# Optimization experiments

Hardware: AMD Instinct MI355X
Metric: run time of the kernel (lower is better)

Reference implementation:

```python
"""Two-layer hybrid decoder trunk with adaLN conditioning.

Layer 0 (even): one combined input projection feeds two parallel head groups:
  A = short gated convolution  y_a = Bg * conv3(Cg * xa)   (8 channel groups x 128)
  B = chunked causal spatial-gating MLP  y_b = u * (tril(W_s) norm(v) + b)  (8 head groups x 128, chunks of 128)
  each branch is multiplied by its own SiLU gate path, then concatenated -> one output projection.
Layer 1 (odd): stick-breaking attention (16 heads x 64, QK-norm, no positional encoding,
  strictly causal), multiplied by a SiLU gate path -> output projection.
Every layer: x += gate(c) * mixer(RMSNorm(x) * (1 + scale(c)) + shift(c)).

Inputs:  x (BATCH, SEQ, D_MODEL) f32, c (BATCH, D_MODEL) f32, plus weights.
Output:  (BATCH, SEQ, D_MODEL).
"""
import jax, jax.numpy as jnp
from jax import lax

D_MODEL = 1024
BATCH = 2
SEQ = 8192
DEPTH = 2

D_A = D_MODEL
CONV_W = 3
D_B = D_MODEL
DH_B = 128
G_B = D_B // DH_B
CHUNK = 128
D_C = D_MODEL
DH_C = 64
H_C = D_C // DH_C
QBLK = 128

IN_AB = 4 * D_A + 3 * D_B
IN_C = 4 * D_C
N_EVEN = (DEPTH + 1) // 2
N_ODD = DEPTH // 2
EPS = 1e-6


def rms_norm(x, g):
    xf = x.astype(jnp.float32)
    y = xf * lax.rsqrt(jnp.mean(xf * xf, axis=-1, keepdims=True) + EPS)
    return (y * g.astype(jnp.float32)).astype(x.dtype)


def conv_sgmlp_mixer(h, w_in, conv_w, sg_norm, sg_w, sg_b, w_out):
    """Parallel head groups A (short gated conv) and B (chunked spatial gating)."""
    bsz, s, _ = h.shape
    proj = h @ w_in
    cuts = [D_A, 2 * D_A, 3 * D_A, 4 * D_A, 4 * D_A + D_B, 4 * D_A + 2 * D_B]
    a_b, a_c, a_x, a_z, b_u, b_v, b_z = jnp.split(proj, cuts, axis=-1)
    conv = lax.conv_general_dilated(
        a_c * a_x, conv_w[:, None, :].astype(h.dtype), window_strides=(1,),
        padding=[(CONV_W - 1, 0)], dimension_numbers=('NWC', 'WIO', 'NWC'),
        feature_group_count=D_A)
    y_a = a_b * conv * jax.nn.silu(a_z)
    nc = s // CHUNK
    v = rms_norm(b_v.reshape(bsz, nc, CHUNK, G_B, DH_B), sg_norm)
    mask = jnp.tril(jnp.ones((CHUNK, CHUNK), dtype=bool))
    w_s = jnp.where(mask[None], sg_w, 0.0)
    sgate = jnp.einsum('gts,bcsgd->bctgd', w_s, v) + sg_b.T[:, :, None]
    y_b = b_u * sgate.reshape(bsz, s, D_B) * jax.nn.silu(b_z)
    return jnp.concatenate([y_a, y_b], axis=-1) @ w_out


def stick_breaking_attention(q, k, v):
    """q, k, v: (B, S, H, dh). A[t,s] = beta_ts * prod_{s<j<t}(1 - beta_tj), s < t."""
    bsz, s, h, dh = q.shape
    nb = s // QBLK
    qf = q.astype(jnp.float32) * (dh ** -0.5)
    kf = k.astype(jnp.float32)
    vf = v.astype(jnp.float32)
    q_blocks = qf.reshape(bsz, nb, QBLK, h, dh).transpose(1, 0, 2, 3, 4)
    key_pos = jnp.arange(s)

    def block(args):
        qb, i = args
        qpos = i * QBLK + jnp.arange(QBLK)
        z = jnp.einsum('bthd,bshd->bhts', qb, kf)
        causal = key_pos[None, :] < qpos[:, None]
        log_beta = jax.nn.log_sigmoid(z)
        log_1mb = jnp.where(causal, log_beta - z, 0.0)
        suffix = lax.cumsum(log_1mb, axis=3, reverse=True) - log_1mb
        w = jnp.where(causal, jnp.exp(log_beta + suffix), 0.0)
        return jnp.einsum('bhts,bshd->bthd', w, vf)

    out = lax.map(block, (q_blocks, jnp.arange(nb)))
    return out.transpose(1, 0, 2, 3, 4).reshape(bsz, s, h, dh).astype(q.dtype)


def stick_breaking_mixer(h, w_in, q_norm, k_norm, w_out):
    bsz, s, _ = h.shape
    q, k, v, z = jnp.split(h @ w_in, 4, axis=-1)
    q = rms_norm(q.reshape(bsz, s, H_C, DH_C), q_norm)
    k = rms_norm(k.reshape(bsz, s, H_C, DH_C), k_norm)
    v = v.reshape(bsz, s, H_C, DH_C)
    o = stick_breaking_attention(q, k, v).reshape(bsz, s, D_C)
    return (o * jax.nn.silu(z)) @ w_out


def setup_inputs(seed: int = 0) -> dict:
    key = jax.random.key(seed)
    ks = jax.random.split(key, 16)

    def nrm(k, shape, scale):
        return jax.random.normal(k, shape, jnp.float32) * scale

    return {
        "x": nrm(ks[0], (BATCH, SEQ, D_MODEL), 1.0),
        "c": nrm(ks[1], (BATCH, D_MODEL), 1.0),
        "ln_g": 1.0 + nrm(ks[2], (DEPTH, D_MODEL), 0.1),
        "ada_w": nrm(ks[3], (DEPTH, D_MODEL, 3 * D_MODEL), D_MODEL ** -0.5),
        "ada_b": nrm(ks[4], (DEPTH, 3 * D_MODEL), 0.1),
        "w_in_ab": nrm(ks[5], (N_EVEN, D_MODEL, IN_AB), D_MODEL ** -0.5),
        "conv_w": nrm(ks[6], (N_EVEN, CONV_W, D_A), CONV_W ** -0.5),
        "sg_norm": 1.0 + nrm(ks[7], (N_EVEN, G_B, DH_B), 0.1),
        "sg_w": nrm(ks[8], (N_EVEN, G_B, CHUNK, CHUNK), CHUNK ** -0.5),
        "sg_b": 1.0 + nrm(ks[9], (N_EVEN, G_B, CHUNK), 0.1),
        "w_out_ab": nrm(ks[10], (N_EVEN, D_A + D_B, D_MODEL), (D_A + D_B) ** -0.5),
        "w_in_c": nrm(ks[11], (N_ODD, D_MODEL, IN_C), D_MODEL ** -0.5),
        "q_norm": 1.0 + nrm(ks[12], (N_ODD, DH_C), 0.1),
        "k_norm": 1.0 + nrm(ks[13], (N_ODD, DH_C), 0.1),
        "w_out_c": nrm(ks[14], (N_ODD, D_C, D_MODEL), D_C ** -0.5),
    }


def reference(x, c, ln_g, ada_w, ada_b, w_in_ab, conv_w, sg_norm, sg_w, sg_b,
              w_out_ab, w_in_c, q_norm, k_norm, w_out_c):
    c_act = jax.nn.silu(c)
    for l in range(DEPTH):
        mod = c_act @ ada_w[l] + ada_b[l]
        shift, scale, gate = jnp.split(mod, 3, axis=-1)
        h = rms_norm(x, ln_g[l]) * (1.0 + scale[:, None, :]) + shift[:, None, :]
        i = l // 2
        if l % 2 == 0:
            out = conv_sgmlp_mixer(h, w_in_ab[i], conv_w[i], sg_norm[i], sg_w[i],
                                   sg_b[i], w_out_ab[i])
        else:
            out = stick_breaking_mixer(h, w_in_c[i], q_norm[i], k_norm[i], w_out_c[i])
        x = x + gate[:, None, :] * out
    return x
```

## Files before the change

kernel.hip:

```cpp
#include <hip/hip_runtime.h>
#include <hip/hip_cooperative_groups.h>
#include <cstdio>
#include <cstdint>
namespace cg = cooperative_groups;

#ifndef MK_MULTI
#define MK_MULTI 0
#endif

#define LAS __attribute__((address_space(3)))
typedef unsigned short bf16_t;
typedef short bf16x8 __attribute__((ext_vector_type(8)));
typedef float f32x4 __attribute__((ext_vector_type(4)));
typedef float f32x16 __attribute__((ext_vector_type(16)));
typedef unsigned u32x4 __attribute__((ext_vector_type(4)));
typedef unsigned u32x2 __attribute__((ext_vector_type(2)));

constexpr int BATCH = 2, SEQ = 8192, D = 1024, M = BATCH * SEQ;
constexpr int IN_AB = 7168, IN_C = 4096;
constexpr float EPS = 1e-6f;
constexpr int NWAVES = 8, NTHR = 512;
constexpr float LOG2E = 1.4426950408889634f;

constexpr size_t MiB = 1u << 20;
// ... 69 lines not shown
        __builtin_amdgcn_global_load_lds((const unsigned*)((const char*)(gbase) + (voff)[_i]), (LAS unsigned*)(lds + (bufoff) + ldsw + _i * 8192), 16, 0, 0); } while (0)
#define PG8_LDA(dst, b, h) do { _Pragma("unroll") for (int m = 0; m < 4; ++m) _Pragma("unroll") for (int k = 0; k < 2; ++k) dst[m][k] = *(const LAS bf16x8*)(lds + PG8_SA(b, h) + aoff + m * 2048 + k * 1024); } while (0)
#define PG8_LDB(dst, b, h) do { _Pragma("unroll") for (int n = 0; n < 2; ++n) _Pragma("unroll") for (int k = 0; k < 2; ++k) dst[n][k] = *(const LAS bf16x8*)(lds + PG8_SB(b, h) + boff + n * 2048 + k * 1024); } while (0)
#define PG8_MMA(ai, bj, At, Bt) do { __builtin_amdgcn_s_setprio(1); _Pragma("unroll") for (int m = 0; m < 4; ++m) _Pragma("unroll") for (int n = 0; n < 2; ++n) _Pragma("unroll") for (int k = 0; k < 2; ++k) \
        acc[ai][bj][m][n] = __builtin_amdgcn_mfma_f32_16x16x32_bf16(Bt[n][k], At[m][k], acc[ai][bj][m][n], 0, 0, 0); __builtin_amdgcn_s_setprio(0); } while (0)
#define PG8_WAIT_V(n) asm volatile("s_waitcnt vmcnt(" #n ")" ::: "memory")
#define PG8_WAIT_L(n) asm volatile("s_waitcnt lgkmcnt(" #n ")" ::: "memory")
#define PG8_BAR __builtin_amdgcn_s_barrier()
#define PG8_SCHED __builtin_amdgcn_sched_barrier(0)
    Unit cur, nxt; int ui = 0;
    if (!S.next(0, cur)) return;
    f32x4 acc[2][2][4][2];
#pragma unroll
    for (int a = 0; a < 2; ++a)
#pragma unroll
        for (int b = 0; b < 2; ++b)
#pragma unroll
            for (int m = 0; m < 4; ++m)
#pragma unroll
                for (int n = 0; n < 2; ++n) acc[a][b][m][n] = (f32x4){0.f, 0.f, 0.f, 0.f};
    bf16x8 At[4][2], B0[2][2], B1[2][2];
    const char* cA = S.baseA(cur); const char* cB = S.baseB(cur);
    if constexpr (SP2) {
        PG8_STAGE(PG8_SB(0, 0), cB, voffB); PG8_STAGE(PG8_SB(0, 1), cB + hstep, voffB); PG8_STAGE(PG8_SA(0, 0), cA, voffA); PG8_STAGE(PG8_SA(0, 1), cA + hstep, voffA);
        if (wr == 1) PG8_BAR;
        PG8_WAIT_V(2); PG8_BAR;
        PG8_STAGE(PG8_SB(1, 0), cB + kstep, voffB); PG8_STAGE(PG8_SA(1, 0), cA + kstep, voffA); PG8_STAGE(PG8_SB(1, 1), cB + hstep + kstep, voffB);
        PG8_WAIT_V(6); PG8_BAR;
    } else {
        PG8_STAGE(PG8_SB(0, 0), cB, voffB); PG8_STAGE(PG8_SA(0, 0), cA, voffA); PG8_STAGE(PG8_SB(0, 1), cB + hstep, voffB); PG8_STAGE(PG8_SA(0, 1), cA + hstep, voffA);
        if (wr == 1) PG8_BAR;
        PG8_WAIT_V(4); PG8_BAR;
        PG8_STAGE(PG8_SB(1, 0), cB + kstep, voffB); PG8_STAGE(PG8_SA(1, 0), cA + kstep, voffA); PG8_STAGE(PG8_SB(1, 1), cB + hstep + kstep, voffB);
        PG8_WAIT_V(6); PG8_BAR;
    }
    for (;;) {
        const bool has_next = S.next(ui + 1, nxt);
        const char* nA = has_next ? S.baseA(nxt) : cA; const char* nB = has_next ? S.baseB(nxt) : cB;
        for (int t = 0; t < nt; t += 2) {
            const bool last = (t == nt - 2);
            const char* a1 = cA + (size_t)(t + 1) * kstep;
            const char* a2 = last ? nA : cA + (size_t)(t + 2) * kstep; const char* b2 = last ? nB : cB + (size_t)(t + 2) * kstep;
            const char* a3 = a2 + kstep; const char* b3 = b2 + kstep;
            if constexpr (SP2) {
            PG8_LDB(B0, 0, 0); PG8_LDB(B1, 0, 1); PG8_SCHED; PG8_LDA(At, 0, 0); PG8_STAGE(PG8_SA(1, 1), a1 + hstep, voffA);
            PG8_WAIT_V(8); PG8_WAIT_L(0); PG8_BAR; PG8_MMA(0, 0, At, B0); PG8_MMA(0, 1, At, B1); PG8_BAR; PG8_SCHED;
            PG8_LDA(At, 0, 1); PG8_STAGE(PG8_SB(0, 0), b2, voffB); PG8_STAGE(PG8_SB(0, 1), b2 + hstep, voffB); PG8_STAGE(PG8_SA(0, 0), a2, voffA);
            PG8_WAIT_V(8); PG8_WAIT_L(0); PG8_BAR; PG8_MMA(1, 0, At, B0); PG8_MMA(1, 1, At, B1); PG8_BAR; PG8_SCHED;
            PG8_LDB(B0, 1, 0); PG8_LDB(B1, 1, 1); PG8_SCHED; PG8_LDA(At, 1, 0); PG8_STAGE(PG8_SA(0, 1), a2 + hstep, voffA);
            PG8_WAIT_V(8); PG8_WAIT_L(0); PG8_BAR; PG8_MMA(0, 0, At, B0); PG8_MMA(0, 1, At, B1); PG8_BAR; PG8_SCHED;
            PG8_LDA(At, 1, 1); PG8_STAGE(PG8_SB(1, 0), b3, voffB); PG8_STAGE(PG8_SB(1, 1), b3 + hstep, voffB); PG8_STAGE(PG8_SA(1, 0), a3, voffA);
            PG8_WAIT_V(8); PG8_WAIT_L(0); PG8_BAR; PG8_MMA(1, 0, At, B0); PG8_MMA(1, 1, At, B1); PG8_BAR; PG8_SCHED;
            } else {
            PG8_LDB(B0, 0, 0); PG8_SCHED; PG8_LDA(At, 0, 0); PG8_STAGE(PG8_SA(1, 1), a1 + hstep, voffA);
            PG8_WAIT_L(8); PG8_BAR; PG8_WAIT_L(0); PG8_MMA(0, 0, At, B0); PG8_BAR; PG8_SCHED;
            PG8_LDB(B1, 0, 1); PG8_STAGE(PG8_SB(0, 0), b2, voffB);
            PG8_BAR; PG8_WAIT_L(0); PG8_MMA(0, 1, At, B1); PG8_BAR;
            PG8_LDA(At, 0, 1); PG8_STAGE(PG8_SA(0, 0), a2, voffA);
            PG8_BAR; PG8_WAIT_L(0); PG8_MMA(1, 0, At, B0); PG8_BAR; PG8_SCHED;
            PG8_STAGE(PG8_SB(0, 1), b2 + hstep, voffB);
            PG8_WAIT_V(6); PG8_BAR; PG8_MMA(1, 1, At, B1); PG8_BAR;
            PG8_LDB(B0, 1, 0); PG8_SCHED; PG8_LDA(At, 1, 0); PG8_STAGE(PG8_SA(0, 1), a2 + hstep, voffA);
            PG8_WAIT_L(8); PG8_BAR; PG8_WAIT_L(0); PG8_MMA(0, 0, At, B0); PG8_BAR; PG8_SCHED;
            PG8_LDB(B1, 1, 1); PG8_STAGE(PG8_SB(1, 0), b3, voffB);
            PG8_BAR; PG8_WAIT_L(0); PG8_MMA(0, 1, At, B1); PG8_BAR;
            PG8_LDA(At, 1, 1); PG8_STAGE(PG8_SA(1, 0), a3, voffA);
            PG8_BAR; PG8_WAIT_L(0); PG8_MMA(1, 0, At, B0); PG8_BAR; PG8_SCHED;
            PG8_STAGE(PG8_SB(1, 1), b3 + hstep, voffB);
            PG8_WAIT_V(6); PG8_BAR; PG8_MMA(1, 1, At, B1); PG8_BAR;
            }
        }
        if constexpr (ALIGN_EPI) { if (wr == 0) PG8_BAR; }
        E(acc, cur, wr, wc, fr, fq);
        if (!has_next) break;
#pragma unroll
        for (int a = 0; a < 2; ++a)
#pragma unroll
            for (int b = 0; b < 2; ++b)
#pragma unroll
                for (int m = 0; m < 4; ++m)
#pragma unroll
                    for (int n = 0; n < 2; ++n) acc[a][b][m][n] = (f32x4){0.f, 0.f, 0.f, 0.f};
        cur = nxt; cA = nA; cB = nB; ++ui;
        if constexpr (ALIGN_EPI) { if (wr == 1) PG8_BAR; }
    }
    PG8_WAIT_V(0);
    if constexpr (!ALIGN_EPI) { if (wr == 0) PG8_BAR; }
    PG8_BAR;
#undef PG8_SA
#undef PG8_SB
#undef PG8_STAGE
#undef PG8_LDA
#undef PG8_LDB
#undef PG8_MMA
#undef PG8_WAIT_V
#undef PG8_WAIT_L
#undef PG8_BAR
#undef PG8_SCHED
}

struct EpiP1 {
    static constexpr bool PERM = true;
    bf16_t* U;
    __device__ __forceinline__ void operator()(const f32x4 (&acc)[2][2][4][2], const Unit& u, int wr, int wc, int fr, int fq) const {
        const int row0 = u.pm * BM + wr * 64 + fr;
        bf16_t* O = U + (size_t)(u.pn >> 3) * ((size_t)M * D);
        if (u.pn < 24) {
            const bool act = u.pn >= 8;
            const int col0 = (u.pn & 7) * 128 + wc * 32 + 8 * fq;
#pragma unroll
            for (int ai = 0; ai < 2; ++ai)
#pragma unroll
                for (int m = 0; m < 4; ++m) { bf16_t* rowp = O + (size_t)(row0 + ai * HALF + m * 16) * D + col0;
                    f32x4 a0 = acc[ai][0][m][0], a1 = acc[ai][0][m][1], b0 = acc[ai][1][m][0], b1 = acc[ai][1][m][1];
                    if (act) {
#pragma unroll
                        for (int j = 0; j < 4; ++j) { b0[j] = silu_f(b0[j]); b1[j] = silu_f(b1[j]); } }
                    a0 = a0 * b0; a1 = a1 * b1;
                    u32x4 w; w.x = cvt_pk_bf16(a0[0], a0[1]); w.y = cvt_pk_bf16(a0[2], a0[3]); w.z = cvt_pk_bf16(a1[0], a1[1]); w.w = cvt_pk_bf16(a1[2], a1[3]);
                    *(u32x4*)rowp = w; }
        } else {
            const int col0 = (u.pn - 24) * 256 + wc * 32 + 8 * fq;
#pragma unroll
            for (int ai = 0; ai < 2; ++ai)
#pragma unroll
                for (int m = 0; m < 4; ++m) { bf16_t* rowp = O + (size_t)(row0 + ai * HALF + m * 16) * D + col0;
#pragma unroll
                    for (int bj = 0; bj < 2; ++bj) { const f32x4 v0 = acc[ai][bj][m][0], v1 = acc[ai][bj][m][1];
                        u32x4 w; w.x = cvt_pk_bf16(v0[0], v0[1]); w.y = cvt_pk_bf16(v0[2], v0[3]); w.z = cvt_pk_bf16(v1[0], v1[1]); w.w = cvt_pk_bf16(v1[2], v1[3]);
                        *(u32x4*)(rowp + bj * HALF) = w; } }
        }
    }
};
struct EpiP5 {
    static constexpr bool PERM = true;
    bf16_t *Q, *VT; const float *qn, *kn;
    const float* ssq; const float* sw;
    __device__ __forceinline__ float rstd_of(int token, int part  ) const { const f32x4 p = *(const f32x4*)(ssq + (size_t)token * 16 + 4 * part); return (p[0] + p[1]) + (p[2] + p[3]); }
    __device__ __forceinline__ void operator()(const f32x4 (&acc)[2][2][4][2], const Unit& u, int wr, int wc, int fr, int fq) const {
        const int row0 = u.pm * BM + wr * 64 + fr;
        if (u.sel == 1) {
            const int col0 = u.pn * BM + wc * 32 + 8 * fq, bt = (u.pn * BM) / SEQ;
            float mine; { const int k = fr, tok = col0 + (k >> 3) * HALF + ((k >> 2) & 1) * 4 + (k & 3);
                const float t = (rstd_of(tok, 0) + rstd_of(tok, 1)) + (rstd_of(tok, 2) + rstd_of(tok, 3)); mine = __builtin_amdgcn_rsqf(t * (1.0f / D) + EPS); }
            f32x4 rs[2][2];
#pragma unroll
            for (int k = 0; k < 16; ++k) rs[k >> 3][(k >> 2) & 1][k & 3] = __shfl(mine, (fq << 4) | k);
#pragma unroll
            for (int ai = 0; ai < 2; ++ai)
#pragma unroll
                for (int m = 0; m < 4; ++m) { const int hd = row0 + ai * HALF + m * 16; const float swv = sw[bt * 4096 + 2048 + hd]; bf16_t* rowp = VT + (size_t)hd * M + col0;
#pragma unroll
                    for (int bj = 0; bj < 2; ++bj) { const f32x4 v0 = acc[ai][bj][m][0] * rs[bj][0] + swv, v1 = acc[ai][bj][m][1] * rs[bj][1] + swv;
                        u32x4 w; w.x = cvt_pk_bf16(v0[0], v0[1]); w.y = cvt_pk_bf16(v0[2], v0[3]); w.z = cvt_pk_bf16(v1[0], v1[1]); w.w = cvt_pk_bf16(v1[2], v1[3]);
                        *(u32x4*)(rowp + bj * HALF) = w; } }
            return;
        }
        const int bt = (u.pm * BM) / SEQ;
        float rs[2][4];
#pragma unroll
        for (int ai = 0; ai < 2; ++ai)
#pragma unroll
            for (int m = 0; m < 4; ++m) { float t = rstd_of(row0 + ai * HALF + m * 16, fq); t += __shfl_xor(t, 16); t += __shfl_xor(t, 32); rs[ai][m] = __builtin_amdgcn_rsqf(t * (1.0f / D) + EPS); }
        if (u.pn >= 8) {
            const int col0 = (u.pn - 8) * BM + wc * 32 + 8 * fq;
            f32x4 s4[2][2];
#pragma unroll
            for (int bj = 0; bj < 2; ++bj)
#pragma unroll
                for (int n = 0; n < 2; ++n) s4[bj][n] = *(const f32x4*)(sw + bt * 4096 + 3072 + col0 + bj * HALF + 4 * n);
#pragma unroll
            for (int ai = 0; ai < 2; ++ai)
#pragma unroll
                for (int m = 0; m < 4; ++m) { bf16_t* rowp = Q + 2 * (size_t)M * D + (size_t)(row0 + ai * HALF + m * 16) * D + col0;
#pragma unroll
                    for (int bj = 0; bj < 2; ++bj) { f32x4 v0 = acc[ai][bj][m][0] * rs[ai][m] + s4[bj][0], v1 = acc[ai][bj][m][1] * rs[ai][m] + s4[bj][1];
#pragma unroll
                        for (int j = 0; j < 4; ++j) { v0[j] = silu_f(v0[j]); v1[j] = silu_f(v1[j]); }
                        u32x4 w; w.x = cvt_pk_bf16(v0[0], v0[1]); w.y = cvt_pk_bf16(v0[2], v0[3]); w.z = cvt_pk_bf16(v1[0], v1[1]); w.w = cvt_pk_bf16(v1[2], v1[3]);
                        *(u32x4*)(rowp + bj * HALF) = w; } }
        } else {
            const bool isq = u.pn < 4; bf16_t* O = Q + (size_t)(u.pn >> 2) * ((size_t)M * D); const float* nw = qn; if (!isq) nw = kn; const float sc = isq ? (LOG2E * 0.125f) : 1.0f;
            const int col0 = (u.pn & 3) * BM + 64 * wc + 8 * fq;
            f32x4 w4[2][2], s4[2][2];
#pragma unroll
            for (int bj = 0; bj < 2; ++bj)
#pragma unroll
                for (int n = 0; n < 2; ++n) { w4[bj][n] = *(const f32x4*)(nw + 32 * bj + 8 * fq + 4 * n); s4[bj][n] = *(const f32x4*)(sw + bt * 4096 + (u.pn >> 2) * 1024 + col0 + 32 * bj + 4 * n); }
#pragma unroll
            for (int ai = 0; ai < 2; ++ai)
#pragma unroll
                for (int m = 0; m < 4; ++m) {
                    f32x4 v[2][2]; float ss = 0.f;
#pragma unroll
                    for (int bj = 0; bj < 2; ++bj)
#pragma unroll
                        for (int n = 0; n < 2; ++n) { v[bj][n] = acc[ai][bj][m][n] * rs[ai][m] + s4[bj][n]; const f32x4 t = v[bj][n]; ss += (t[0] * t[0] + t[1] * t[1]) + (t[2] * t[2] + t[3] * t[3]); }
                    ss += __shfl_xor(ss, 16); ss += __shfl_xor(ss, 32);
                    const float rq = __builtin_amdgcn_rsqf(ss * (1.0f / 64.0f) + EPS) * sc;
                    bf16_t* rowp = O + (size_t)(row0 + ai * HALF + m * 16) * D + col0;
#pragma unroll
                    for (int bj = 0; bj < 2; ++bj) { const f32x4 v0 = v[bj][0] * rq * w4[bj][0], v1 = v[bj][1] * rq * w4[bj][1];
                        u32x4 w; w.x = cvt_pk_bf16(v0[0], v0[1]); w.y = cvt_pk_bf16(v0[2], v0[3]); w.z = cvt_pk_bf16(v1[0], v1[1]); w.w = cvt_pk_bf16(v1[2], v1[3]);
                        *(u32x4*)(rowp + 32 * bj) = w; } }
        }
    }
};
template <bool STATS> struct EpiRes {
    static constexpr bool PERM = true;
    const void* base; void* out; const float* gate; const float* lng; const float* scale; bf16_t* xm; float* ssq;
    __device__ __forceinline__ void operator()(const f32x4 (&acc)[2][2][4][2], const Unit& u, int wr, int wc, int fr, int fq) const {
        const int row0 = u.pm * BM + wr * 64 + fr, col0 = u.pn * BM + wc * 32 + 8 * fq, bt = (u.pm * BM) / SEQ;
        f32x4 gv[2][2], mv[2][2];
#pragma unroll
        for (int bj = 0; bj < 2; ++bj)
#pragma unroll
            for (int n = 0; n < 2; ++n) { gv[bj][n] = *(const f32x4*)(gate + bt * 3072 + col0 + bj * HALF + 4 * n);
                if (STATS) mv[bj][n] = *(const f32x4*)(lng + col0 + bj * HALF + 4 * n) * (*(const f32x4*)(scale + bt * 3072 + col0 + bj * HALF + 4 * n) + 1.0f); }
        constexpr int MB = STATS ? 2 : 4;
#pragma unroll
        for (int ai = 0; ai < 2; ++ai)
#pragma unroll
        for (int mb = 0; mb < 4; mb += MB) {
            f32x4 bf[MB][2][2]; u32x4 bh[MB][2];
#pragma unroll
            for (int mm = 0; mm < MB; ++mm) { const size_t off = (size_t)(row0 + ai * HALF + (mb + mm) * 16) * D + col0;
#pragma unroll
                for (int bj = 0; bj < 2; ++bj) {
                    if (STATS) { bf[mm][bj][0] = *(const f32x4*)((const float*)base + off + bj * HALF); bf[mm][bj][1] = *(const f32x4*)((const float*)base + off + bj * HALF + 4); }
                    else bh[mm][bj] = *(const u32x4*)((const bf16_t*)base + off + bj * HALF); } }
#pragma unroll
            for (int mm = 0; mm < MB; ++mm) { const int m = mb + mm; const int row = row0 + ai * HALF + m * 16; const size_t off = (size_t)row * D + col0; float ss = 0.f;
#pragma unroll
                for (int bj = 0; bj < 2; ++bj) { f32x4 b0, b1;
                    if (STATS) { b0 = bf[mm][bj][0]; b1 = bf[mm][bj][1]; }
                    else { const u32x4 t = bh[mm][bj]; b0 = (f32x4){bf_lo(t.x), bf_hi(t.x), bf_lo(t.y), bf_hi(t.y)}; b1 = (f32x4){bf_lo(t.z), bf_hi(t.z), bf_lo(t.w), bf_hi(t.w)}; }
                    const f32x4 o0 = b0 + gv[bj][0] * acc[ai][bj][m][0], o1 = b1 + gv[bj][1] * acc[ai][bj][m][1];
                    if (STATS) { u32x4 w; w.x = cvt_pk_bf16(o0[0], o0[1]); w.y = cvt_pk_bf16(o0[2], o0[3]); w.z = cvt_pk_bf16(o1[0], o1[1]); w.w = cvt_pk_bf16(o1[2], o1[3]);
                        *(u32x4*)((bf16_t*)out + off + bj * HALF) = w;
                        ss += (o0[0] * o0[0] + o0[1] * o0[1]) + (o0[2] * o0[2] + o0[3] * o0[3]) + (o1[0] * o1[0] + o1[1] * o1[1]) + (o1[2] * o1[2] + o1[3] * o1[3]);
                        const f32x4 x0 = o0 * mv[bj][0], x1 = o1 * mv[bj][1];
                        u32x4 w2; w2.x = cvt_pk_bf16(x0[0], x0[1]); w2.y = cvt_pk_bf16(x0[2], x0[3]); w2.z = cvt_pk_bf16(x1[0], x1[1]); w2.w = cvt_pk_bf16(x1[2], x1[3]);
                        *(u32x4*)(xm + off + bj * HALF) = w2; }
                    else { *(f32x4*)((float*)out + off + bj * HALF) = o0; *(f32x4*)((float*)out + off + bj * HALF + 4) = o1; } }
                if (STATS) { ss += __shfl_xor(ss, 16); ss += __shfl_xor(ss, 32); if (fq == 0) ssq[(size_t)row * 16 + u.pn * 4 + wc] = ss; } }
        }
    }
};
}

#define XB_TMO      128
#define XB_XCNT(j)  (256  + 64 * (j))
#define XB_XSUB(j)  (1280 + 64 * (j))
#define XB_XGEN(j)  (2304 + 64 * (j))
#define XB_TOP      3328
#define XB_TOPGEN   3392
#define XCD_BAR_WORDS 3456
#define XB_SPIN_CAP (1u << 18)
__device__ __forceinline__ unsigned xb_ld(unsigned* p)              { return __hip_atomic_load(p, __ATOMIC_RELAXED, __HIP_MEMORY_SCOPE_AGENT); }
__device__ __forceinline__ unsigned xb_add(unsigned* p, unsigned v) { return __hip_atomic_fetch_add(p, v, __ATOMIC_RELAXED, __HIP_MEMORY_SCOPE_AGENT); }
__device__ __forceinline__ unsigned xb_xcc_id() { return (unsigned)__builtin_amdgcn_s_getreg((3 << 11) | 20) & 0xFu; }
#define XB_SPIN(cond, bar) do { unsigned _sp = 0; while (cond) { __builtin_amdgcn_s_sleep(1); \
    if ((++_sp & 255u) == 0u) { if (xb_ld(&(bar)[XB_TMO])) break; if (_sp > XB_SPIN_CAP) { atomicAdd(&(bar)[XB_TMO], 1u); break; } } } } while (0)
struct XcdBarrier { unsigned* bar; unsigned x; volatile LAS unsigned* st; };
__device__ __forceinline__ XcdBarrier xcd_barrier_post(unsigned* bar, volatile LAS unsigned* st) {
    XcdBarrier b; b.bar = bar; b.x = xb_xcc_id(); b.st = st;
    if (threadIdx.x == 0) (void)xb_add(&bar[XB_XCNT(b.x)], 1u);
    return b;
}
__device__ __forceinline__ void xcd_barrier_complete(unsigned* bar, unsigned x, unsigned& nloc, unsigned& nx) {
    const unsigned G = gridDim.x * gridDim.y * gridDim.z;
    unsigned sum, cnt, mine, sp = 0u;
    for (;;) {
        sum = 0u; cnt = 0u; mine = 0u;
#pragma unroll
        for (unsigned j = 0; j < 16; ++j) { const unsigned c = xb_ld(&bar[XB_XCNT(j)]); sum += c; cnt += (c > 0u) ? 1u : 0u; mine = (j == x) ? c : mine; }
        if (sum == G) break;
        __builtin_amdgcn_s_sleep(1);
        if ((++sp & 255u) == 0u) { if (xb_ld(&bar[XB_TMO])) break; if (sp > XB_SPIN_CAP) { atomicAdd(&bar[XB_TMO], 1u); break; } }
    }
    nloc = mine > 0u ? mine : 1u; nx = cnt > 0u ? cnt : 1u;
}
__device__ __forceinline__ void xcd_barrier(const XcdBarrier& b) {
    asm volatile("s_waitcnt vmcnt(0)" ::: "memory");
    __syncthreads();
    if (threadIdx.x == 0) {
        unsigned* bar = b.bar;
        __builtin_amdgcn_s_waitcnt(0);
        unsigned nloc = b.st[0], nx = b.st[1];
        if (nloc == 0u) { xcd_barrier_complete(bar, b.x, nloc, nx); b.st[0] = nloc; b.st[1] = nx; }
        const unsigned old = xb_add(&bar[XB_XSUB(b.x)], 1u);
        const unsigned gen = old / nloc;
        if (old + 1u == (gen + 1u) * nloc) {
            __builtin_amdgcn_fence(__ATOMIC_RELEASE, "agent");
            asm volatile("s_waitcnt vmcnt(0)" ::: "memory");
            const unsigned og = xb_add(&bar[XB_TOP], 1u);
            const unsigned tg = og / nx;
            if (og + 1u == (tg + 1u) * nx) xb_add(&bar[XB_TOPGEN], 1u);
            else XB_SPIN(xb_ld(&bar[XB_TOPGEN]) == tg, bar);
            __builtin_amdgcn_fence(__ATOMIC_ACQUIRE, "agent");
            xb_add(&bar[XB_XGEN(b.x)], 1u);
            asm volatile("s_waitcnt vmcnt(0)" ::: "memory");
        } else {
            XB_SPIN(xb_ld(&bar[XB_XGEN(b.x)]) == gen, bar);
            __builtin_amdgcn_fence(__ATOMIC_ACQUIRE, "agent");
            asm volatile("s_waitcnt vmcnt(0)" ::: "memory");
        }
    }
    __syncthreads();
}

struct Args {
    const float *x, *c, *ln_g, *ada_w, *ada_b, *w_in_ab, *conv_w, *sg_norm, *sg_w, *sg_b, *w_out_ab, *w_in_c, *q_norm, *k_norm, *w_out_c;
    float* out; unsigned char* ws; int ph_lo, ph_hi;
};

__device__ __forceinline__ int ab_row(int c) {
    const int seg = c >> 10, cc = c & 1023, t = cc >> 7, r = cc & 127;
    switch (seg) {
        case 1: return 256 * t + r;
        case 2: return 256 * t + 128 + r;
        case 0: return 256 * (8 + t) + r;
        case 3: return 256 * (8 + t) + 128 + r;
        case 4: return 256 * (16 + t) + r;
        case 6: return 256 * (16 + t) + 128 + r;
        default: return 256 * 24 + cc;
    }
}
__device__ __forceinline__ int c_row(int c) {
    const int seg = c >> 10, cc = c & 1023;
    if (seg == 2) return 3072 + cc;
    if (seg == 3) return 2048 + cc;
    const int tile = cc >> 8, ct = cc & 255, hh = ct >> 6, bj = (ct >> 5) & 1, i = ct & 31;
    return seg * 1024 + tile * 256 + 128 * bj + 32 * hh + i;
}
template <int MODE>
__device__ __forceinline__ void p0_transpose_item(const float* W, int K, int N, bf16_t* WT, LAS float* scr, int item, int lane) {
    const int nblk = N / 32, kb = item / nblk, nb = item % nblk, k0 = 64 * kb, n0 = 32 * nb;
    const int rb = MODE == 1 ? ab_row(n0) : (MODE == 2 ? c_row(n0) : n0);
#pragma unroll 8
    for (int i = 0; i < 32; ++i) { const int kk = 2 * i + (lane >> 5); scr[kk * 33 + (lane & 31)] = W[(size_t)(k0 + kk) * N + n0 + (lane & 31)]; }
    asm volatile("s_waitcnt lgkmcnt(0)" ::: "memory");
    const int c = lane & 7;
#pragma unroll
    for (int j = 0; j < 4; ++j) { const int n = (lane >> 3) + 8 * j; const LAS float* s = scr + (8 * c) * 33 + n;
        u32x4 o; o.x = cvt_pk_bf16(s[0 * 33], s[1 * 33]); o.y = cvt_pk_bf16(s[2 * 33], s[3 * 33]); o.z = cvt_pk_bf16(s[4 * 33], s[5 * 33]); o.w = cvt_pk_bf16(s[6 * 33], s[7 * 33]);
        *(u32x4*)(WT + (size_t)(rb + n) * K + k0 + 8 * c) = o; }
    asm volatile("s_waitcnt lgkmcnt(0)" ::: "memory");
}

__device__ __forceinline__ float wave_sum(float v) {
#pragma unroll
    for (int o = 1; o < 64; o <<= 1) v += __shfl_xor(v, o);
    return v;
}
__device__ __forceinline__ void rms_phase(const float* X, const float* g, const float* mod  , bf16_t* H, int gw, int NGW, int lane) {
    for (int b = 0; b < BATCH; ++b) {
        f32x4 mul[4], sh[4];
#pragma unroll
        for (int j = 0; j < 4; ++j) { const int col = 4 * lane + 256 * j; const f32x4 gg = *(const f32x4*)(g + col), sc = *(const f32x4*)(mod + b * 3072 + 1024 + col);
            sh[j] = *(const f32x4*)(mod + b * 3072 + col); mul[j] = gg * (sc + 1.0f); }
#pragma unroll 4
        for (int r = gw; r < SEQ; r += NGW) {
            const size_t m = (size_t)b * SEQ + r;
            const f32x4* xr = (const f32x4*)(X + m * D) + lane;
            f32x4 v[4]; float s = 0.f;
#pragma unroll
            for (int j = 0; j < 4; ++j) { v[j] = xr[64 * j]; s += (v[j].x * v[j].x + v[j].y * v[j].y) + (v[j].z * v[j].z + v[j].w * v[j].w); }
            const float rstd = __builtin_amdgcn_rsqf(wave_sum(s) * (1.f / D) + EPS);
            u32x2* o8 = (u32x2*)(H + m * D) + lane;
#pragma unroll
            for (int j = 0; j < 4; ++j) { const f32x4 o = v[j] * rstd * mul[j] + sh[j]; u32x2 w; w.x = cvt_pk_bf16(o.x, o.y); w.y = cvt_pk_bf16(o.z, o.w); o8[64 * j] = w; }
        }
    }
}

__device__ __forceinline__ void mixer_phase(LAS unsigned char* lds, const bf16_t* U, const bf16_t* Gt, const bf16_t* UZ, const bf16_t* V, const float* conv_w, const float* sg_norm,
                                            const bf16_t* WTR, const float* sg_b, bf16_t* Y, int vcu, int G) {
    const int tid = threadIdx.x, lane = tid & 63, w = __builtin_amdgcn_readfirstlane(tid >> 6), fr = lane & 15, fq = lane >> 4;
    constexpr int PT = 136;
    LAS bf16_t* VNT = (LAS bf16_t*)lds;
    LAS bf16_t* WL = (LAS bf16_t*)(lds + 128 * PT * 2);
    LAS float* SG = (LAS float*)(lds + 2 * 128 * PT * 2);
    int g_staged = -1;
    const int c8 = tid & 15, rg = tid >> 4;
    const int s = tid >> 2, qd = tid & 3;
    for (int unit = vcu; unit < BATCH * 64 * 8; unit += G) {
        const int g = unit & 7, cch = (unit >> 3) & 63, b = unit >> 9; const size_t r0 = (size_t)b * SEQ + cch * 128;
        const int ch = 128 * g + 8 * c8; const size_t row = r0 + 4 * rg;
        u32x4 ur[6], gv[4], vv[4], uz[4];
        const bool halo0 = (cch == 0 && rg == 0);
#pragma unroll
        for (int i = 0; i < 4; ++i) vv[i] = *(const u32x4*)(V + (r0 + s) * D + 128 * g + 32 * qd + 8 * i);
#pragma unroll
        for (int i = 0; i < 6; ++i) { if (i < 2 && halo0) ur[i] = (u32x4){0u, 0u, 0u, 0u}; else ur[i] = *(const u32x4*)(U + (row + i - 2) * D + ch); }
#pragma unroll
        for (int i = 0; i < 4; ++i) gv[i] = *(const u32x4*)(Gt + (row + i) * D + ch);
#pragma unroll
        for (int i = 0; i < 4; ++i) uz[i] = *(const u32x4*)(UZ + (r0 + s) * D + 128 * g + 32 * qd + 8 * i);
        if (g != g_staged) {
            __syncthreads();
            const bf16_t* wp = WTR + ((size_t)g * 128 + s) * 128 + 32 * qd;
#pragma unroll
            for (int i = 0; i < 4; ++i) *(LAS u32x4*)(WL + s * PT + 32 * qd + 8 * i) = *(const u32x4*)(wp + 8 * i);
            g_staged = g;
        }
        { float v[32]; float ss = 0.f;
#pragma unroll
          for (int i = 0; i < 4; ++i)
#pragma unroll
              for (int p = 0; p < 4; ++p) { v[8 * i + 2 * p] = bf_lo(vv[i][p]); v[8 * i + 2 * p + 1] = bf_hi(vv[i][p]); }
#pragma unroll
          for (int i = 0; i < 32; ++i) ss += v[i] * v[i];
          ss += __shfl_xor(ss, 1); ss += __shfl_xor(ss, 2);
          const float rs = __builtin_amdgcn_rsqf(ss * (1.0f / 128.0f) + EPS);
          const float* nw = sg_norm + g * 128 + 32 * qd;
#pragma unroll
          for (int i = 0; i < 32; i += 2) { const unsigned pk = cvt_pk_bf16(v[i] * rs * nw[i], v[i + 1] * rs * nw[i + 1]);
              VNT[(32 * qd + i) * PT + s] = (bf16_t)(pk & 0xffffu); VNT[(32 * qd + i + 1) * PT + s] = (bf16_t)(pk >> 16); }
        }
        { float cw[3][8];
#pragma unroll
          for (int k = 0; k < 3; ++k) { const f32x4 a = *(const f32x4*)(conv_w + k * D + ch), bq = *(const f32x4*)(conv_w + k * D + ch + 4);
              cw[k][0] = a.x; cw[k][1] = a.y; cw[k][2] = a.z; cw[k][3] = a.w; cw[k][4] = bq.x; cw[k][5] = bq.y; cw[k][6] = bq.z; cw[k][7] = bq.w; }
#pragma unroll
          for (int i = 0; i < 4; ++i) { float o[8];
#pragma unroll
              for (int p = 0; p < 4; ++p) { const unsigned u0 = ur[i][p], u1 = ur[i + 1][p], u2 = ur[i + 2][p];
                  o[2 * p] = bf_lo(gv[i][p]) * (cw[0][2 * p] * bf_lo(u0) + cw[1][2 * p] * bf_lo(u1) + cw[2][2 * p] * bf_lo(u2));
                  o[2 * p + 1] = bf_hi(gv[i][p]) * (cw[0][2 * p + 1] * bf_hi(u0) + cw[1][2 * p + 1] * bf_hi(u1) + cw[2][2 * p + 1] * bf_hi(u2)); }
              u32x4 wv; wv.x = cvt_pk_bf16(o[0], o[1]); wv.y = cvt_pk_bf16(o[2], o[3]); wv.z = cvt_pk_bf16(o[4], o[5]); wv.w = cvt_pk_bf16(o[6], o[7]);
              *(u32x4*)(Y + (row + i) * 2048 + ch) = wv; }
        }
        __syncthreads();
        f32x4 acc[8];
#pragma unroll
        for (int tt = 0; tt < 8; ++tt) acc[tt] = (f32x4){0.f, 0.f, 0.f, 0.f};
#pragma unroll
        for (int ks = 0; ks < 4; ++ks) { const bf16x8 a = *(const LAS bf16x8*)(VNT + (16 * w + fr) * PT + 32 * ks + 8 * fq);
#pragma unroll
            for (int tt = 2 * ks; tt < 8; ++tt) { const bf16x8 bw = *(const LAS bf16x8*)(WL + (16 * tt + fr) * PT + 32 * ks + 8 * fq);
                acc[tt] = __builtin_amdgcn_mfma_f32_16x16x32_bf16(a, bw, acc[tt], 0, 0, 0); } }
#pragma unroll
        for (int tt = 0; tt < 8; ++tt) { const int t = 16 * tt + fr; const float bb = sg_b[g * 128 + t];
            *(LAS f32x4*)(SG + t * 132 + 16 * w + 4 * fq) = acc[tt] + bb; }
        __syncthreads();
        { bf16_t* yp = Y + (r0 + s) * 2048 + 1024 + 128 * g + 32 * qd;
#pragma unroll
          for (int i = 0; i < 4; ++i) { const f32x4 s0 = *(const LAS f32x4*)(SG + s * 132 + 32 * qd + 8 * i), s1 = *(const LAS f32x4*)(SG + s * 132 + 32 * qd + 8 * i + 4);
              u32x4 wv; wv.x = cvt_pk_bf16(bf_lo(uz[i].x) * s0.x, bf_hi(uz[i].x) * s0.y); wv.y = cvt_pk_bf16(bf_lo(uz[i].y) * s0.z, bf_hi(uz[i].y) * s0.w);
              wv.z = cvt_pk_bf16(bf_lo(uz[i].z) * s1.x, bf_hi(uz[i].z) * s1.y); wv.w = cvt_pk_bf16(bf_lo(uz[i].w) * s1.z, bf_hi(uz[i].w) * s1.w);
              *(u32x4*)(yp + 8 * i) = wv; }
        }
    }
    __syncthreads();
}

__device__ __forceinline__ int crow(int i, int hi) { return (i & 3) + 8 * (i >> 2) + 4 * hi; }
__device__ __forceinline__ void attn_load_k(bf16x8 (&kf)[4], bool in_lds, LAS unsigned char* KL, int kl0, const bf16_t* kg, int ql, int hi) {
    if (in_lds) { const int r = kl0 + ql; LAS unsigned char* rp = KL + r * 128; const int sw = (r >> 1) & 7;
#pragma unroll
        for (int kk = 0; kk < 4; ++kk) kf[kk] = *(const LAS bf16x8*)(rp + (((2 * kk + hi) ^ sw) << 4));
    } else {
#pragma unroll
        for (int kk = 0; kk < 4; ++kk) kf[kk] = *(const bf16x8*)(kg + 16 * kk);
    }
}
__device__ __forceinline__ void attn_phase(LAS unsigned char* lds, const bf16_t* Q, const bf16_t* Kb, const bf16_t* VT, const bf16_t* Zs, bf16_t* OZ, int vcu, int G) {
    const int tid = threadIdx.x, lane = tid & 63, w = __builtin_amdgcn_readfirstlane(tid >> 6), ql = lane & 31, hi = lane >> 5;
    constexpr float STOP = 5.421010862427522e-20f;
    LAS unsigned char* KL = lds;
    LAS unsigned char* VL = lds + 49152;
    constexpr int NU = BATCH * 16 * (SEQ / 256);
    u32x4 sk[6], sv[6];
#define ATT_DECODE(u_, h_, rb_, q0b_, kw0_) const int h_ = ((u_) >> 5) & 15; const size_t rb_ = (size_t)((u_) >> 9) * SEQ; const int q0b_ = 256 * ((u_) & 31), kw0_ = q0b_ >= 128 ? q0b_ - 128 : 0;
#define ATT_LOAD_STAGE(u_) do { ATT_DECODE(u_, h__, rb__, q0b__, kw0__) \
        _Pragma("unroll") for (int i = 0; i < 6; ++i) { const int idx = tid + NTHR * i, r = idx >> 3, c = idx & 7; sk[i] = *(const u32x4*)(Kb + (rb__ + kw0__ + r) * D + h__ * 64 + 8 * c); } \
        _Pragma("unroll") for (int i = 0; i < 6; ++i) { const int idx = tid + NTHR * i, d = idx / 48, ch = idx % 48; sv[i] = *(const u32x4*)(VT + (size_t)(h__ * 64 + d) * M + rb__ + kw0__ + 8 * ch); } } while (0)
    if (vcu < NU) ATT_LOAD_STAGE(vcu);
    for (int unit = vcu; unit < NU; unit += G) {
        ATT_DECODE(unit, h, rowbase, q0b, kw0)
        const int qblk = unit & 31;
        const int qb = 8 * qblk + w, q0 = 32 * qb;
        bf16x8 qf[4];
        { const bf16_t* qp = Q + (rowbase + q0 + ql) * D + h * 64 + 8 * hi;
#pragma unroll
          for (int kk = 0; kk < 4; ++kk) qf[kk] = *(const bf16x8*)(qp + 16 * kk); }
        u32x2 zz[8];
        { const bf16_t* zp = Zs + (rowbase + q0 + ql) * D + h * 64 + 4 * hi;
#pragma unroll
          for (int g4 = 0; g4 < 4; ++g4) { zz[g4] = *(const u32x2*)(zp + 8 * g4); zz[4 + g4] = *(const u32x2*)(zp + 32 + 8 * g4); } }
        asm volatile("" ::: "memory");
#pragma unroll
        for (int i = 0; i < 6; ++i) { const int idx = tid + NTHR * i, r = idx >> 3, c = idx & 7;
            *(LAS u32x4*)(KL + r * 128 + ((c ^ ((r >> 1) & 7)) << 4)) = sk[i]; }
#pragma unroll
        for (int i = 0; i < 6; ++i) { const int idx = tid + NTHR * i, d = idx / 48, ch = idx % 48;
            { u32x4 v = sv[i]; const int gp = (2 * ch) ^ (d & 31);
                if (d & 1) { const u32x4 t = v; v.x = t.z; v.y = t.w; v.z = t.x; v.w = t.y; }
                *(LAS u32x4*)(VL + d * 768 + ((gp & ~1) << 3)) = v; } }
        __syncthreads();
        { const int nu_ = unit + G < NU ? unit + G : unit; ATT_LOAD_STAGE(nu_); }
        f32x16 o0, o1;
#pragma unroll
        for (int i = 0; i < 16; ++i) { o0[i] = 0.f; o1[i] = 0.f; }
        float carry = 1.f;
#define ATT_TILE(IN_LDS_) { const int key0 = 32 * kt; \
            u32x2 vf[2][2][2]; \
            if (IN_LDS_) { const int g0 = ((key0 - kw0) >> 2) + hi; \
_Pragma("unroll") \
                for (int dh = 0; dh < 2; ++dh) { LAS unsigned char* rp = VL + (32 * dh + ql) * 768; \
_Pragma("unroll") \
                    for (int s = 0; s < 2; ++s) { vf[dh][s][0] = *(const LAS u32x2*)(rp + (((g0 + 4 * s) ^ ql) << 3)); vf[dh][s][1] = *(const LAS u32x2*)(rp + (((g0 + 4 * s + 2) ^ ql) << 3)); } } \
            } else { const bf16_t* vp = VT + (size_t)(h * 64 + ql) * M + rowbase + key0 + 4 * hi; \
_Pragma("unroll") \
                for (int dh = 0; dh < 2; ++dh) \
_Pragma("unroll") \
                    for (int s = 0; s < 2; ++s) { vf[dh][s][0] = *(const u32x2*)(vp + (size_t)dh * 32 * M + 16 * s); vf[dh][s][1] = *(const u32x2*)(vp + (size_t)dh * 32 * M + 16 * s + 8); } } \
            bf16x8 kf[4]; \
            attn_load_k(kf, IN_LDS_, KL, key0 - kw0, Kb + (rowbase + key0 + ql) * D + h * 64 + 8 * hi, ql, hi); \
            f32x16 S; \
_Pragma("unroll") \
            for (int i = 0; i < 16; ++i) S[i] = 0.f; \
_Pragma("unroll") \
            for (int kk = 0; kk < 4; ++kk) S = __builtin_amdgcn_mfma_f32_32x32x16_bf16(kf[kk], qf[kk], S, 0, 0, 0); \
            float be[16], om[16]; \
            const bool diag = (kt == qb); \
_Pragma("unroll") \
            for (int i = 0; i < 16; ++i) { const float zc = __builtin_fmaxf(S[i], -126.0f); const float E = fast_exp2(-zc); float bv = fast_rcp(1.0f + E); float ov = E * bv; \
                if (diag) { const bool valid = crow(i, hi) < ql; bv = valid ? bv : 0.f; ov = valid ? ov : 1.f; } \
                be[i] = bv; om[i] = ov; } \
            float gs[4], pg[4]; \
_Pragma("unroll") \
            for (int gi = 0; gi < 4; ++gi) { gs[gi] = (om[4 * gi] * om[4 * gi + 1]) * (om[4 * gi + 2] * om[4 * gi + 3]); pg[gi] = __shfl_xor(gs[gi], 32); } \
            float run = carry; float wv[16]; \
_Pragma("unroll") \
            for (int gi = 3; gi >= 0; --gi) { const float base = hi == 0 ? run * pg[gi] : run; \
                const float s3 = base, s2 = s3 * om[4 * gi + 3], s1 = s2 * om[4 * gi + 2], s0 = s1 * om[4 * gi + 1]; \
                wv[4 * gi + 3] = be[4 * gi + 3] * s3; wv[4 * gi + 2] = be[4 * gi + 2] * s2; wv[4 * gi + 1] = be[4 * gi + 1] * s1; wv[4 * gi] = be[4 * gi] * s0; \
                run *= gs[gi] * pg[gi]; } \
            carry = run; \
_Pragma("unroll") \
            for (int s = 0; s < 2; ++s) { u32x4 pk; pk.x = cvt_pk_bf16(wv[8 * s], wv[8 * s + 1]); pk.y = cvt_pk_bf16(wv[8 * s + 2], wv[8 * s + 3]); pk.z = cvt_pk_bf16(wv[8 * s + 4], wv[8 * s + 5]); pk.w = cvt_pk_bf16(wv[8 * s + 6], wv[8 * s + 7]); \
                const bf16x8 pf = __builtin_bit_cast(bf16x8, pk); \
                { u32x4 a; a.x = vf[0][s][0].x; a.y = vf[0][s][0].y; a.z = vf[0][s][1].x; a.w = vf[0][s][1].y; o0 = __builtin_amdgcn_mfma_f32_32x32x16_bf16(__builtin_bit_cast(bf16x8, a), pf, o0, 0, 0, 0); } \
                { u32x4 a; a.x = vf[1][s][0].x; a.y = vf[1][s][0].y; a.z = vf[1][s][1].x; a.w = vf[1][s][1].y; o1 = __builtin_amdgcn_mfma_f32_32x32x16_bf16(__builtin_bit_cast(bf16x8, a), pf, o1, 0, 0, 0); } } }
        int kt = qb; bool done = false;
        for (; kt >= 0 && 32 * kt >= kw0; --kt) {
            ATT_TILE(true)
            if (__all(carry < STOP)) { done = true; break; }
        }
        if (!done) for (; kt >= 0; --kt) {
            ATT_TILE(false)
            if (__all(carry < STOP)) break;
        }
#undef ATT_TILE
        bf16_t* op = OZ + (rowbase + q0 + ql) * D + h * 64 + 4 * hi;
#pragma unroll
        for (int g4 = 0; g4 < 4; ++g4) {
            { const u32x2 z2 = zz[g4]; u32x2 wo; wo.x = cvt_pk_bf16(o0[4 * g4] * bf_lo(z2.x), o0[4 * g4 + 1] * bf_hi(z2.x)); wo.y = cvt_pk_bf16(o0[4 * g4 + 2] * bf_lo(z2.y), o0[4 * g4 + 3] * bf_hi(z2.y)); *(u32x2*)(op + 8 * g4) = wo; }
            { const u32x2 z2 = zz[4 + g4]; u32x2 wo; wo.x = cvt_pk_bf16(o1[4 * g4] * bf_lo(z2.x), o1[4 * g4 + 1] * bf_hi(z2.x)); wo.y = cvt_pk_bf16(o1[4 * g4 + 2] * bf_lo(z2.y), o1[4 * g4 + 3] * bf_hi(z2.y)); *(u32x2*)(op + 32 + 8 * g4) = wo; }
        }
        __syncthreads();
    }
#undef ATT_DECODE
#undef ATT_LOAD_STAGE
}

constexpr int N_PHASES = 9;
__global__ void __launch_bounds__(NTHR, 2) hybrid_fwd(Args a) {
    extern __shared__ __attribute__((aligned(16))) unsigned char lds_raw[];
    LAS unsigned char* lds = (LAS unsigned char*)lds_raw;
    const int tid = threadIdx.x, lane = tid & 63, wave = __builtin_amdgcn_readfirstlane(tid >> 6);
    const int G = gridDim.x, bx = blockIdx.x;
    const int vcu = (G % 8 == 0) ? (bx % 8) * (G / 8) + bx / 8 : bx;
    const int gw = vcu * NWAVES + wave, NGW = G * NWAVES;
    unsigned char* ws = a.ws;
    float* MOD = (float*)(ws + WS_MOD); float* SWp = (float*)(ws + WS_SW); float* SSQ = (float*)(ws + WS_SSQ);
    bf16_t* WAB = (bf16_t*)(ws + WS_WAB); bf16_t* WOAB = (bf16_t*)(ws + WS_WOAB); bf16_t* WC = (bf16_t*)(ws + WS_WC); bf16_t* WOC = (bf16_t*)(ws + WS_WOC);
    bf16_t* H0 = (bf16_t*)(ws + WS_H0); bf16_t* Y = (bf16_t*)(ws + WS_Y);
    bf16_t* Ub = (bf16_t*)(ws + WS_U); bf16_t* Gb = (bf16_t*)(ws + WS_G); bf16_t* UZb = (bf16_t*)(ws + WS_UZ); bf16_t* Vb = (bf16_t*)(ws + WS_V);
    bf16_t* X1 = (bf16_t*)(ws + WS_X1); bf16_t* H1 = (bf16_t*)(ws + WS_H1);
    bf16_t* Qb = (bf16_t*)(ws + WS_Q); bf16_t* Kb = (bf16_t*)(ws + WS_K); bf16_t* Zb = (bf16_t*)(ws + WS_Z); bf16_t* VTb = (bf16_t*)(ws + WS_VT); bf16_t* OZb = (bf16_t*)(ws + WS_OZ);
    const int lo = a.ph_lo, hi = a.ph_hi;
#define IN(k) (lo <= (k) && (k) < hi)
    volatile LAS unsigned* bst = (volatile LAS unsigned*)(lds + LDS_BYTES - 64);
    if (tid < 4) bst[tid] = 0u;
    __syncthreads();
    XcdBarrier xbar; xbar.bar = (unsigned*)(ws + WS_CTL); xbar.x = 0; xbar.st = bst;
    if (hi - lo > 1) xbar = xcd_barrier_post((unsigned*)(ws + WS_CTL), bst);
#define SEAM(k) do { if (IN(k) && IN((k) + 1)) xcd_barrier(xbar); } while (0)

    if (IN(0)) {
        for (int task = bx; task < 192; task += G) {
            LAS float* sc_l = (LAS float*)lds; LAS float* red = sc_l + 2048;
            for (int i = tid; i < BATCH * D; i += NTHR) { const float v = a.c[i]; sc_l[i] = v / (1.0f + __expf(-v)); }
            __syncthreads();
            const int l = task / 96, n0 = (task % 96) * 32, kc = wave * 2 + (lane >> 5), n = n0 + (lane & 31);
            const float* W = a.ada_w + (size_t)l * D * 3072 + (size_t)(kc * 64) * 3072 + n;
            float a0 = 0.f, a1 = 0.f;
#pragma unroll
            for (int k = 0; k < 64; ++k) { const float wv = W[(size_t)k * 3072]; a0 += sc_l[kc * 64 + k] * wv; a1 += sc_l[D + kc * 64 + k] * wv; }
            red[(kc * 2 + 0) * 32 + (lane & 31)] = a0; red[(kc * 2 + 1) * 32 + (lane & 31)] = a1;
            __syncthreads();
            if (tid < 64) { const int b = tid >> 5, nn = tid & 31; float s = 0.f;
#pragma unroll
                for (int k = 0; k < 16; ++k) s += red[(k * 2 + b) * 32 + nn];
                MOD[(l * 2 + b) * 3072 + n0 + nn] = s + a.ada_b[l * 3072 + n0 + nn]; }
            __syncthreads();
        }
        for (int i = gw * 64 + lane; i < 8 * 128 * 128 / 8; i += NGW * 64) {
            const int e0 = 8 * i, t = (e0 >> 7) & 127, s0 = e0 & 127; const f32x4 p = *(const f32x4*)(a.sg_w + e0), q = *(const f32x4*)(a.sg_w + e0 + 4);
            float e[8] = {p.x, p.y, p.z, p.w, q.x, q.y, q.z, q.w};
#pragma unroll
            for (int k = 0; k < 8; ++k) if (s0 + k > t) e[k] = 0.f;
            u32x4 wv; wv.x = cvt_pk_bf16(e[0], e[1]); wv.y = cvt_pk_bf16(e[2], e[3]); wv.z = cvt_pk_bf16(e[4], e[5]); wv.w = cvt_pk_bf16(e[6], e[7]);
            *(u32x4*)((bf16_t*)(ws + WS_WTR) + e0) = wv; }
        LAS float* scr = (LAS float*)(lds + wave * 16384);
        constexpr int I_AB = (D / 64) * (IN_AB / 32), I_OAB = (2048 / 64) * (D / 32), I_C = (D / 64) * (IN_C / 32), I_OC = (D / 64) * (D / 32);
        for (int it = gw; it < I_AB; it += NGW) p0_transpose_item<1>(a.w_in_ab, D, IN_AB, WAB, scr, it, lane);
    }
    SEAM(0);
    if (IN(1)) {
        rms_phase(a.x, a.ln_g, MOD, H0, gw, NGW, lane);
        { LAS float* scr = (LAS float*)(lds + wave * 16384);
          constexpr int I_OAB = (2048 / 64) * (D / 32), I_C = (D / 64) * (IN_C / 32), I_OC = (D / 64) * (D / 32);
          for (int it = gw; it < I_OAB + I_C + I_OC; it += NGW) {
              int r = it;
              if (r < I_OAB) { p0_transpose_item<0>(a.w_out_ab, 2048, D, WOAB, scr, r, lane); continue; } r -= I_OAB;
              if (r < I_C) { p0_transpose_item<2>(a.w_in_c, D, IN_C, WC, scr, r, lane); continue; } r -= I_C;
              p0_transpose_item<0>(a.w_out_c, D, D, WOC, scr, r, lane);
          } }
    }
    SEAM(1);
    if (IN(2)) { pg8::Sched2 S; S.init(H0, WAB, M, IN_AB, nullptr, nullptr, 0, 0, D, G, bx);
        pg8::EpiP1 E{Ub}; pg8::gemm_phase<pg8::EpiP1, true, true>(lds, S, E); }
    SEAM(2);
    if (IN(3)) {
        { f32x4 s0[2][2], s1[2][2];
#pragma unroll
          for (int c = 0; c < 2; ++c)
#pragma unroll
              for (int q = 0; q < 2; ++q) { s0[c][q] = *(const f32x4*)(MOD + 2 * 3072 + 512 * c + 8 * lane + 4 * q); s1[c][q] = *(const f32x4*)(MOD + 3 * 3072 + 512 * c + 8 * lane + 4 * q); }
          for (int n = gw; n < IN_C; n += NGW) {
              const bf16_t* wr_ = WC + (size_t)c_row(n) * D + 8 * lane; float a0 = 0.f, a1 = 0.f;
#pragma unroll
              for (int c = 0; c < 2; ++c) { const u32x4 t = *(const u32x4*)(wr_ + 512 * c);
                  const f32x4 w0 = (f32x4){bf_lo(t.x), bf_hi(t.x), bf_lo(t.y), bf_hi(t.y)}, w1 = (f32x4){bf_lo(t.z), bf_hi(t.z), bf_lo(t.w), bf_hi(t.w)};
                  const f32x4 p0 = w0 * s0[c][0] + w1 * s0[c][1], p1 = w0 * s1[c][0] + w1 * s1[c][1];
                  a0 += (p0[0] + p0[1]) + (p0[2] + p0[3]); a1 += (p1[0] + p1[1]) + (p1[2] + p1[3]); }
              a0 = wave_sum(a0); a1 = wave_sum(a1);
              if (lane == 0) { SWp[n] = a0; SWp[4096 + n] = a1; } } }
    }
    if (IN(3)) mixer_phase(lds, Ub, Gb, UZb, Vb, a.conv_w, a.sg_norm, (const bf16_t*)(ws + WS_WTR), a.sg_b, Y, vcu, G);
    SEAM(3);
    if (IN(4)) { pg8::Sched2 S; S.init(Y, WOAB, M, D, nullptr, nullptr, 0, 0, 2048, G, bx);
        pg8::EpiRes<true> E{a.x, X1, MOD + 2048, a.ln_g + D, MOD + 2 * 3072 + 1024, H1, SSQ}; pg8::gemm_phase<pg8::EpiRes<true>, true, true>(lds, S, E); }
    if (IN(4) && IN(6)) xcd_barrier(xbar);
    if (IN(6)) { pg8::Sched2 S; S.init(H1, WC, M, 3072, WC + (size_t)3072 * D, H1, D, M, D, G, bx);
        pg8::EpiP5 E{Qb, VTb, a.q_norm, a.k_norm, SSQ, SWp}; pg8::gemm_phase<pg8::EpiP5, true, true>(lds, S, E); }
    SEAM(6);
    if (IN(7)) attn_phase(lds, Qb, Kb, VTb, Zb, OZb, vcu, G);
    SEAM(7);
    if (IN(8)) { pg8::Sched2 S; S.init(OZb, WOC, M, D, nullptr, nullptr, 0, 0, D, G, bx);
        pg8::EpiRes<false> E{X1, a.out, MOD + 2 * 3072 + 2048, nullptr, nullptr, nullptr, nullptr}; pg8::gemm_phase<pg8::EpiRes<false>, true, true>(lds, S, E); }
#undef IN
#undef SEAM
}

extern "C" void kernel_launch(void* const* d_in, const int* in_sizes, int n_in, void* d_out, int out_size, void* d_ws, size_t ws_size, hipStream_t stream) {
    static int grid = 0;
    if (grid == 0) {
        if (n_in != 15 || in_sizes[0] != M * D || out_size != M * D || ws_size < WS_END) { fprintf(stderr, "kernel_launch: unexpected problem geometry (n_in %d, ws %zu)\n", n_in, ws_size); grid = -1; return; }
        int dev = 0, cus = 0, per_cu = 0;
        (void)hipGetDevice(&dev); (void)hipDeviceGetAttribute(&cus, hipDeviceAttributeMultiprocessorCount, dev);
        if (hipFuncSetAttribute((const void*)hybrid_fwd, hipFuncAttributeMaxDynamicSharedMemorySize, LDS_BYTES) != hipSuccess) { fprintf(stderr, "kernel_launch: hipFuncSetAttribute failed\n"); grid = -1; return; }
        if (hipOccupancyMaxActiveBlocksPerMultiprocessor(&per_cu, (const void*)hybrid_fwd, NTHR, LDS_BYTES) != hipSuccess || per_cu < 1) { fprintf(stderr, "kernel_launch: occupancy query says %d\n", per_cu); per_cu = 1; }
        (void)hipGetLastError();
        grid = cus * per_cu;
    }
    if (grid < 0) return;
    Args a{};
    a.x = (const float*)d_in[0]; a.c = (const float*)d_in[1]; a.ln_g = (const float*)d_in[2]; a.ada_w = (const float*)d_in[3]; a.ada_b = (const float*)d_in[4];
    a.w_in_ab = (const float*)d_in[5]; a.conv_w = (const float*)d_in[6]; a.sg_norm = (const float*)d_in[7]; a.sg_w = (const float*)d_in[8]; a.sg_b = (const float*)d_in[9];
    a.w_out_ab = (const float*)d_in[10]; a.w_in_c = (const float*)d_in[11]; a.q_norm = (const float*)d_in[12]; a.k_norm = (const float*)d_in[13]; a.w_out_c = (const float*)d_in[14];
    a.out = (float*)d_out; a.ws = (unsigned char*)d_ws;
#if MK_MULTI
    for (int p = 0; p < N_PHASES; ++p) { a.ph_lo = p; a.ph_hi = p + 1; hipLaunchKernelGGL(hybrid_fwd, dim3(grid), dim3(NTHR), LDS_BYTES, stream, a); }
#else
    a.ph_lo = 0; a.ph_hi = N_PHASES;
    (void)hipMemsetAsync((char*)d_ws + WS_CTL, 0, CTL_ZERO_BYTES, stream);
    void* args[] = {&a};
    hipError_t e = hipLaunchCooperativeKernel((const void*)hybrid_fwd, dim3(grid), dim3(NTHR), args, LDS_BYTES, stream);
    if (e != hipSuccess) fprintf(stderr, "kernel_launch: cooperative launch failed: %s (grid %d)\n", hipGetErrorString(e), grid);
#endif
}
```

Before: 585.7 us.

## Split phase-0 grid barrier into arrive/wait to overlap weight transpose

Replaces the full grid barrier between phase 0 and phase 1 with a split arrive/wait barrier. Blocks arrive right after writing the modulation vectors and the masked spatial-gating weights, then run the w_in_ab transpose, and only wait for the other blocks afterwards. This hides barrier latency behind the transpose work. The existing spin condition changes from == to <= so generation counting stays consistent, and the added complexity brings some risk of ordering or generation mismatch on later barriers.

Result: no change. 580.2 us (-0.9%).

```diff
diff --git a/kernel.hip b/kernel.hip
--- a/kernel.hip
+++ b/kernel.hip
@@ -395,10 +395,45 @@
             xb_add(&bar[XB_XGEN(b.x)], 1u);
             asm volatile("s_waitcnt vmcnt(0)" ::: "memory");
         } else {
-            XB_SPIN(xb_ld(&bar[XB_XGEN(b.x)]) == gen, bar);
+            XB_SPIN(xb_ld(&bar[XB_XGEN(b.x)]) <= gen, bar);
             __builtin_amdgcn_fence(__ATOMIC_ACQUIRE, "agent");
             asm volatile("s_waitcnt vmcnt(0)" ::: "memory");
         }
+    }
+    __syncthreads();
+}
+
+__device__ __forceinline__ void xcd_barrier_arrive(const XcdBarrier& b) {
+    asm volatile("s_waitcnt vmcnt(0)" ::: "memory");
+    __syncthreads();
+    if (threadIdx.x == 0) {
+        unsigned* bar = b.bar;
+        __builtin_amdgcn_s_waitcnt(0);
+        unsigned nloc = b.st[0], nx = b.st[1];
+        if (nloc == 0u) { xcd_barrier_complete(bar, b.x, nloc, nx); b.st[0] = nloc; b.st[1] = nx; }
+        const unsigned old = xb_add(&bar[XB_XSUB(b.x)], 1u);
+        const unsigned gen = old / nloc;
+        unsigned lead = 0u;
+        if (old + 1u == (gen + 1u) * nloc) {
+            lead = 1u;
+            __builtin_amdgcn_fence(__ATOMIC_RELEASE, "agent");
+            asm volatile("s_waitcnt vmcnt(0)" ::: "memory");
+            const unsigned og = xb_add(&bar[XB_TOP], 1u);
+            const unsigned tg = og / nx;
+            if (og + 1u == (tg + 1u) * nx) xb_add(&bar[XB_TOPGEN], 1u);
+        }
+        b.st[2] = lead;
+    }
+}
+__device__ __forceinline__ void xcd_barrier_wait(const XcdBarrier& b, unsigned k) {
+    asm volatile("s_waitcnt vmcnt(0)" ::: "memory");
+    __syncthreads();
+    if (threadIdx.x == 0) {
+        unsigned* bar = b.bar;
+        XB_SPIN(xb_ld(&bar[XB_TOPGEN]) <= k, bar);
+        __builtin_amdgcn_fence(__ATOMIC_ACQUIRE, "agent");
+        if (b.st[2]) xb_add(&bar[XB_XGEN(b.x)], 1u);
+        asm volatile("s_waitcnt vmcnt(0)" ::: "memory");
     }
     __syncthreads();
 }
@@ -709,11 +744,13 @@
             for (int k = 0; k < 8; ++k) if (s0 + k > t) e[k] = 0.f;
             u32x4 wv; wv.x = cvt_pk_bf16(e[0], e[1]); wv.y = cvt_pk_bf16(e[2], e[3]); wv.z = cvt_pk_bf16(e[4], e[5]); wv.w = cvt_pk_bf16(e[6], e[7]);
             *(u32x4*)((bf16_t*)(ws + WS_WTR) + e0) = wv; }
+        const bool split0 = IN(1);
+        if (split0) xcd_barrier_arrive(xbar);
         LAS float* scr = (LAS float*)(lds + wave * 16384);
         constexpr int I_AB = (D / 64) * (IN_AB / 32), I_OAB = (2048 / 64) * (D / 32), I_C = (D / 64) * (IN_C / 32), I_OC = (D / 64) * (D / 32);
         for (int it = gw; it < I_AB; it += NGW) p0_transpose_item<1>(a.w_in_ab, D, IN_AB, WAB, scr, it, lane);
-    }
-    SEAM(0);
+        if (split0) xcd_barrier_wait(xbar, 0u);
+    }
     if (IN(1)) {
         rms_phase(a.x, a.ln_g, MOD, H0, gw, NGW, lane);
         { LAS float* scr = (LAS float*)(lds + wave * 16384);
```
